# Kernel optimization log

Measured on AMD Instinct MI355X. Metric: run time of the kernel, lower is better.

Reference implementation:

```python
import jax
import jax.numpy as jnp
from jax import lax


D_MODEL = 2048
BATCH = 1
SEQ = 8192
DEPTH = 4

ML_HEADS = 4
ML_DIM = D_MODEL // 16
ML_WIDTH = ML_HEADS * ML_DIM
ML_CONV = 3
FORGET_BIAS_LO = 3.0
FORGET_BIAS_HI = 6.0
NEG_INIT = -1e30
RET_HEADS = 4
RET_QK = D_MODEL // 32
RET_V = D_MODEL // 16
RET_WIDTH = RET_HEADS * RET_V
RET_DECAY_BASE = 5.0
MLA_HEADS = 8
MLA_NOPE = D_MODEL // 16
ROPE_DIM = D_MODEL // 32
MLA_V = D_MODEL // 16
MLA_Q_RANK = D_MODEL // 4
MLA_KV_RANK = D_MODEL // 8
MLA_WIDTH = MLA_HEADS * MLA_V
MIX_WIDTH = ML_WIDTH + RET_WIDTH + MLA_WIDTH
IN_SIZES = (ML_WIDTH, ML_WIDTH, ML_WIDTH, ML_WIDTH, 4 * ML_HEADS,
            RET_HEADS * RET_QK, RET_HEADS * RET_QK, RET_WIDTH, RET_WIDTH,
            MLA_Q_RANK, MLA_KV_RANK, ROPE_DIM)
IN_WIDTH = sum(IN_SIZES)
D_FF = 4 * D_MODEL
CHUNK = 128
Q_BLOCK = 128
ROPE_THETA = 10000.0
EPS = 1e-6


def _split_points():
    pts, acc = [], 0
    for s in IN_SIZES[:-1]:
        acc += s
        pts.append(acc)
    return pts


def _rms(x, g):
    xf = x.astype(jnp.float32)
    y = xf * lax.rsqrt(jnp.mean(xf * xf, axis=-1, keepdims=True) + EPS)
    return (y * g.astype(jnp.float32)).astype(x.dtype)


def _head_rms(h, g):
    B, S, H, d = h.shape
    hf = h.astype(jnp.float32)
    y = hf * lax.rsqrt(jnp.mean(hf * hf, axis=-1, keepdims=True) + EPS)
    return y.reshape(B, S, H * d) * g.astype(jnp.float32)


def _rope_tables(positions):
    half = ROPE_DIM // 2
    inv = ROPE_THETA ** (-jnp.arange(half, dtype=jnp.float32) / half)
    ang = positions.astype(jnp.float32)[..., None] * inv
    return jnp.cos(ang)[:, :, None, :], jnp.sin(ang)[:, :, None, :]


def _apply_rope(x, cos, sin):
    x1, x2 = jnp.split(x.astype(jnp.float32), 2, axis=-1)
    return jnp.concatenate([x1 * cos - x2 * sin, x2 * cos + x1 * sin], axis=-1).astype(x.dtype)


def _centred_conv(x, w):
    K = w.shape[0]
    pad = K // 2
    S = x.shape[1]
    xp = jnp.pad(x, ((0, 0), (pad, pad), (0, 0)))
    return sum(xp[:, j:j + S] * w[j] for j in range(K))


def _mlstm_chunkwise(q, k, v, log_i, log_f):
    B, H, S, d = q.shape
    nc = S // CHUNK
    qc = (q * d ** -0.5).reshape(B, H, nc, CHUNK, d)
    kc = k.reshape(B, H, nc, CHUNK, d)
    vc = v.reshape(B, H, nc, CHUNK, d)
    lic = log_i.reshape(B, H, nc, CHUNK)
    b = jnp.cumsum(log_f.reshape(B, H, nc, CHUNK), axis=-1)
    b_last = b[..., -1]
    w_end = b_last[..., None] - b + lic
    m_loc = jnp.max(w_end, axis=-1)
    e_end = jnp.exp(w_end - m_loc[..., None])
    c_loc = jnp.einsum('bhnld,bhnle,bhnl->bhnde', kc, vc, e_end)
    n_loc = jnp.einsum('bhnld,bhnl->bhnd', kc, e_end)

    def step(carry, inp):
        c, n, m = carry
        c_l, n_l, m_l, b_l = inp
        m_new = jnp.maximum(b_l + m, m_l)
        a = jnp.exp(b_l + m - m_new)
        g = jnp.exp(m_l - m_new)
        c_new = a[..., None, None] * c + g[..., None, None] * c_l
        n_new = a[..., None] * n + g[..., None] * n_l
        return (c_new, n_new, m_new), (c, n, m)

    init = (jnp.zeros((B, H, d, d), jnp.float32), jnp.zeros((B, H, d), jnp.float32),
            jnp.full((B, H), NEG_INIT, jnp.float32))
    xs = (jnp.moveaxis(c_loc, 2, 0), jnp.moveaxis(n_loc, 2, 0),
          jnp.moveaxis(m_loc, 2, 0), jnp.moveaxis(b_last, 2, 0))
    _, (c_st, n_st, m_st) = lax.scan(step, init, xs)
    c_st = jnp.moveaxis(c_st, 0, 2)
    n_st = jnp.moveaxis(n_st, 0, 2)
    m_st = jnp.moveaxis(m_st, 0, 2)

    mask = jnp.tril(jnp.ones((CHUNK, CHUNK), dtype=bool))
    d_log = jnp.where(mask, b[..., :, None] - b[..., None, :] + lic[..., None, :], -jnp.inf)
    inter_log = b + m_st[..., None]
    m_t = jnp.maximum(jnp.max(d_log, axis=-1), inter_log)
    w_intra = jnp.exp(d_log - m_t[..., None])
    w_inter = jnp.exp(inter_log - m_t)
    s = jnp.einsum('bhnld,bhnsd->bhnls', qc, kc) * w_intra
    num = (jnp.einsum('bhnls,bhnse->bhnle', s, vc)
           + w_inter[..., None] * jnp.einsum('bhnld,bhnde->bhnle', qc, c_st))
    den = jnp.sum(s, axis=-1) + w_inter * jnp.einsum('bhnld,bhnd->bhnl', qc, n_st)
    h = num / jnp.maximum(jnp.abs(den), jnp.exp(-m_t))[..., None]
    return h.reshape(B, H, S, d)


def _retention_chunkwise(q, k, v, log_gamma):
    B, H, S, dk = q.shape
    dv = v.shape[-1]
    nc = S // CHUNK
    qc = q.reshape(B, H, nc, CHUNK, dk)
    kc = k.reshape(B, H, nc, CHUNK, dk)
    vc = v.reshape(B, H, nc, CHUNK, dv)
    idx = jnp.arange(CHUNK, dtype=jnp.float32)
    diff = idx[:, None] - idx[None, :]
    lower = diff >= 0
    decay = jnp.where(lower[None], jnp.exp(jnp.where(lower, diff, 0.0)[None] * log_gamma[:, None, None]), 0.0)
    scores = jnp.einsum('bhnld,bhnsd->bhnls', qc, kc) * decay[None, :, None]
    y_intra = jnp.einsum('bhnls,bhnse->bhnle', scores, vc)
    zeta = jnp.exp((CHUNK - 1.0 - idx)[None, :] * log_gamma[:, None])
    r_loc = jnp.einsum('bhnld,bhnle,hl->bhnde', kc, vc, zeta)
    chunk_decay = jnp.exp(CHUNK * log_gamma)[None, :, None, None]

    def step(r, r_l):
        return chunk_decay * r + r_l, r

    _, r_start = lax.scan(step, jnp.zeros((B, H, dk, dv), jnp.float32), jnp.moveaxis(r_loc, 2, 0))
    r_start = jnp.moveaxis(r_start, 0, 2)
    inner = jnp.exp((idx + 1.0)[None, :] * log_gamma[:, None])
    y_inter = jnp.einsum('bhnld,bhnde->bhnle', qc, r_start) * inner[None, :, None, :, None]
    return (y_intra + y_inter).reshape(B, H, S, dv)


def _mlstm_group(q, k, v, o, gates, b_gates, w_conv, g_out):
    B, S, _ = q.shape
    qk = jax.nn.silu(_centred_conv(jnp.concatenate([q, k], axis=-1), w_conv))
    q, k = jnp.split(qk, 2, axis=-1)

    def to_heads(t):
        return t.astype(jnp.float32).reshape(B, S, ML_HEADS, ML_DIM).transpose(0, 2, 1, 3)

    qh, kh, vh = to_heads(q), to_heads(k), to_heads(v)
    gp = (gates + b_gates).astype(jnp.float32).reshape(B, S, 4, ML_HEADS).transpose(2, 0, 3, 1)
    i_fwd, f_fwd, i_bwd, f_bwd = gp[0], gp[1], gp[2], gp[3]

    def flip(t):
        return jnp.flip(t, axis=2)

    h_fwd = _mlstm_chunkwise(qh, kh, vh, i_fwd, jax.nn.log_sigmoid(f_fwd))
    h_bwd = flip(_mlstm_chunkwise(flip(qh), flip(kh), flip(vh), flip(i_bwd), jax.nn.log_sigmoid(flip(f_bwd))))
    h = (h_fwd + h_bwd).transpose(0, 2, 1, 3)
    return (jax.nn.sigmoid(o.astype(jnp.float32)) * _head_rms(h, g_out)).astype(v.dtype)


def _retention_group(q, k, v, g, cos, sin, g_out):
    B, S, _ = q.shape
    qh = _apply_rope(q.reshape(B, S, RET_HEADS, RET_QK), cos, sin).astype(jnp.float32).transpose(0, 2, 1, 3)
    kh = (_apply_rope(k.reshape(B, S, RET_HEADS, RET_QK), cos, sin).astype(jnp.float32)
          * RET_QK ** -0.5).transpose(0, 2, 1, 3)
    vh = v.astype(jnp.float32).reshape(B, S, RET_HEADS, RET_V).transpose(0, 2, 1, 3)
    log_gamma = jnp.log1p(-jnp.exp2(-RET_DECAY_BASE - jnp.arange(RET_HEADS, dtype=jnp.float32)))

    def flip(t):
        return jnp.flip(t, axis=2)

    y = (_retention_chunkwise(qh, kh, vh, log_gamma)
         + flip(_retention_chunkwise(flip(qh), flip(kh), flip(vh), log_gamma[::-1])))
    y = y.transpose(0, 2, 1, 3)
    return (jax.nn.silu(g.astype(jnp.float32)) * _head_rms(y, g_out)).astype(v.dtype)


def _mla_group(c_q, c_kv, k_rope, cos, sin, g_q_norm, w_q_up, g_kv_norm, w_kv_up):
    B, S, _ = c_q.shape
    q = (_rms(c_q, g_q_norm) @ w_q_up).reshape(B, S, MLA_HEADS, MLA_NOPE + ROPE_DIM)
    q = jnp.concatenate([q[..., :MLA_NOPE], _apply_rope(q[..., MLA_NOPE:], cos, sin)], axis=-1)
    kv = (_rms(c_kv, g_kv_norm) @ w_kv_up).reshape(B, S, MLA_HEADS, MLA_NOPE + MLA_V)
    k_nope, v = kv[..., :MLA_NOPE], kv[..., MLA_NOPE:]
    k_r = _apply_rope(k_rope[:, :, None, :], cos, sin)
    k = jnp.concatenate([k_nope, jnp.broadcast_to(k_r, (B, S, MLA_HEADS, ROPE_DIM))], axis=-1)
    scale = (MLA_NOPE + ROPE_DIM) ** -0.5
    nb = S // Q_BLOCK
    q_blocks = q.reshape(B, nb, Q_BLOCK, MLA_HEADS, MLA_NOPE + ROPE_DIM).transpose(1, 0, 2, 3, 4)

    def attend(qb):
        s = jnp.einsum('bqhd,bkhd->bhqk', qb, k).astype(jnp.float32) * scale
        p = jax.nn.softmax(s, axis=-1)
        return jnp.einsum('bhqk,bkhd->bqhd', p.astype(v.dtype), v)

    o = lax.map(attend, q_blocks)
    return o.transpose(1, 0, 2, 3, 4).reshape(B, S, MLA_WIDTH)


def _mixer(h, cos, sin, w_in, b_gates, w_conv, g_ml_out, g_ret_out, g_q_norm, w_q_up,
           g_kv_norm, w_kv_up, w_out):
    proj = h @ w_in
    (ml_q, ml_k, ml_v, ml_o, ml_gates, r_q, r_k, r_v, r_g,
     c_q, c_kv, k_rope) = jnp.split(proj, _split_points(), axis=-1)
    y_ml = _mlstm_group(ml_q, ml_k, ml_v, ml_o, ml_gates, b_gates, w_conv, g_ml_out)
    y_ret = _retention_group(r_q, r_k, r_v, r_g, cos, sin, g_ret_out)
    y_mla = _mla_group(c_q, c_kv, k_rope, cos, sin, g_q_norm, w_q_up, g_kv_norm, w_kv_up)
    y = jnp.concatenate([y_ml.astype(h.dtype), y_ret.astype(h.dtype), y_mla.astype(h.dtype)], axis=-1)
    return y @ w_out


def setup_inputs(seed: int = 0) -> dict:
    key = jax.random.key(seed)
    ks = jax.random.split(key, 20)

    def nrm(k, shape, scale):
        return jax.random.normal(k, shape, jnp.float32) * scale

    def gain(k, shape):
        return 1.0 + 0.02 * jax.random.normal(k, shape, jnp.float32)

    x = nrm(ks[0], (BATCH, SEQ, D_MODEL), 1.0)
    positions = (jax.random.randint(ks[1], (BATCH, 1), 0, 1024, dtype=jnp.int32)
                 + jnp.arange(SEQ, dtype=jnp.int32)[None, :]).astype(jnp.int32)
    forget = jnp.linspace(FORGET_BIAS_LO, FORGET_BIAS_HI, ML_HEADS, dtype=jnp.float32)
    zeros = jnp.zeros((ML_HEADS,), jnp.float32)
    b_gates = jnp.concatenate([zeros, forget, zeros, forget])[None, :] + nrm(ks[2], (DEPTH, 4 * ML_HEADS), 0.1)
    return {
        'x': x,
        'positions': positions,
        'g_mix': gain(ks[3], (DEPTH, D_MODEL)),
        'w_in': nrm(ks[4], (DEPTH, D_MODEL, IN_WIDTH), D_MODEL ** -0.5),
        'b_gates': b_gates,
        'w_conv': nrm(ks[5], (DEPTH, ML_CONV, 2 * ML_WIDTH), ML_CONV ** -0.5),
        'g_ml_out': gain(ks[6], (DEPTH, ML_WIDTH)),
        'g_ret_out': gain(ks[7], (DEPTH, RET_WIDTH)),
        'g_q_norm': gain(ks[8], (DEPTH, MLA_Q_RANK)),
        'w_q_up': nrm(ks[9], (DEPTH, MLA_Q_RANK, MLA_HEADS * (MLA_NOPE + ROPE_DIM)), MLA_Q_RANK ** -0.5),
        'g_kv_norm': gain(ks[10], (DEPTH, MLA_KV_RANK)),
        'w_kv_up': nrm(ks[11], (DEPTH, MLA_KV_RANK, MLA_HEADS * (MLA_NOPE + MLA_V)), MLA_KV_RANK ** -0.5),
        'w_out': nrm(ks[12], (DEPTH, MIX_WIDTH, D_MODEL), MIX_WIDTH ** -0.5),
        'g_ffn': gain(ks[13], (DEPTH, D_MODEL)),
        'w_ff1': nrm(ks[14], (DEPTH, D_MODEL, D_FF), D_MODEL ** -0.5),
# ... rest of the reference not shown
```

## Files before the change

### kernel.hip

```cpp
#include <hip/hip_runtime.h>
#include <hip/hip_cooperative_groups.h>
#include <cstdio>
#include <cstdint>
namespace cg = cooperative_groups;

typedef unsigned short bf16_t;
typedef short bf16x8 __attribute__((ext_vector_type(8)));
typedef short s16x4 __attribute__((ext_vector_type(4)));
typedef float f32x4 __attribute__((ext_vector_type(4)));
typedef float f32x16 __attribute__((ext_vector_type(16)));
typedef unsigned u32x4 __attribute__((ext_vector_type(4)));
typedef unsigned u32x2 __attribute__((ext_vector_type(2)));
#define LAS __attribute__((address_space(3)))

constexpr int S_ = 8192, DM = 2048, NPROJ = 4432, NPROJP = 4608, DFF = 8192, NLAYER = 4;
constexpr float EPS_ = 1e-6f;
constexpr int LDS_BYTES = 147456;

constexpr int PC_MLQ = 0, PC_MLK = 512, PC_MLV = 1024, PC_MLO = 1536, PC_GATE = 2048, PC_RQ = 2064, PC_RK = 2320, PC_RV = 2576, PC_RG = 3088,
              PC_CQ = 3600, PC_CKV = 4112, PC_KR = 4368;

constexpr size_t SZ_WIN = (size_t)NPROJP * DM * 2, SZ_WQ = (size_t)1536 * 512 * 2, SZ_WKV = (size_t)2048 * 256 * 2, SZ_WOUT = (size_t)DM * DM * 2,
                 SZ_W1 = (size_t)DFF * DM * 2, SZ_W2 = (size_t)DM * DFF * 2;
constexpr size_t WO_IN = 0, WO_Q = WO_IN + SZ_WIN, WO_KV = WO_Q + SZ_WQ, WO_OUT = WO_KV + SZ_WKV, WO_1 = WO_OUT + SZ_WOUT, WO_2 = WO_1 + SZ_W1, SZ_WL = WO_2 + SZ_W2;
// ... 35 lines not shown
    const float* w_out; const float* g_ffn; const float* w_ff1; const float* w_ff2; const float* g_final;
    float* out; unsigned char* ws;
    int ph_lo, ph_hi;
};

__device__ __forceinline__ unsigned cvt_pk_bf16(float lo, float hi) { unsigned r; asm volatile("v_cvt_pk_bf16_f32 %0, %1, %2" : "=v"(r) : "v"(lo), "v"(hi)); return r; }
__device__ __forceinline__ int ltid() { int t = threadIdx.x; asm volatile("" : "+v"(t)); return t; }
__device__ __forceinline__ int lbid() { int t = blockIdx.x; asm volatile("" : "+s"(t)); return t; }
__device__ __forceinline__ float bf2f(bf16_t b) { return __uint_as_float(((unsigned)b) << 16); }
__device__ __forceinline__ float bflo(unsigned w) { return __uint_as_float(w << 16); }
__device__ __forceinline__ float bfhi(unsigned w) { return __uint_as_float(w & 0xffff0000u); }
__device__ __forceinline__ bf16_t f2bf(float f) { return (bf16_t)(cvt_pk_bf16(f, 0.f) & 0xffffu); }
__device__ __forceinline__ float wave_sum(float v) { for (int o = 32; o > 0; o >>= 1) v += __shfl_xor(v, o); return v; }
__device__ __forceinline__ float wave_max(float v) { for (int o = 32; o > 0; o >>= 1) v = fmaxf(v, __shfl_xor(v, o)); return v; }
__device__ __forceinline__ void unpack8(u32x4 w, float* f) { f[0] = bflo(w.x); f[1] = bfhi(w.x); f[2] = bflo(w.y); f[3] = bfhi(w.y); f[4] = bflo(w.z); f[5] = bfhi(w.z); f[6] = bflo(w.w); f[7] = bfhi(w.w); }
__device__ __forceinline__ u32x4 pack8(const float* f) { u32x4 w; w.x = cvt_pk_bf16(f[0], f[1]); w.y = cvt_pk_bf16(f[2], f[3]); w.z = cvt_pk_bf16(f[4], f[5]); w.w = cvt_pk_bf16(f[6], f[7]); return w; }


#define XB_TMO      128
#define XB_XCNT(j)  (256  + 64 * (j))
#define XB_XSUB(j)  (1280 + 64 * (j))
#define XB_XGEN(j)  (2304 + 64 * (j))
#define XB_TOP      3328
#define XB_TOPGEN   3392
#define XCD_BAR_WORDS 3456
#define XB_SPIN_CAP (1u << 18)

__device__ __forceinline__ unsigned xb_ld(unsigned* p)              { return __hip_atomic_load(p, __ATOMIC_RELAXED, __HIP_MEMORY_SCOPE_AGENT); }
__device__ __forceinline__ unsigned xb_add(unsigned* p, unsigned v) { return __hip_atomic_fetch_add(p, v, __ATOMIC_RELAXED, __HIP_MEMORY_SCOPE_AGENT); }
__device__ __forceinline__ unsigned xb_xcc_id() { return (unsigned)__builtin_amdgcn_s_getreg((3 << 11) | 20) & 0xFu; }
// ... 211 lines not shown
#pragma unroll
                for (int bj = 0; bj < 2; ++bj) { float o[8]; unpack8(old[ai][m][bj], o);
                    const f32x4 a0 = acc[ai][bj][m][0], a1 = acc[ai][bj][m][1];
                    float v[8] = {o[0] + a0[0], o[1] + a0[1], o[2] + a0[2], o[3] + a0[3], o[4] + a1[0], o[5] + a1[1], o[6] + a1[2], o[7] + a1[3]};
#pragma unroll
                    for (int k = 0; k < 8; ++k) part += v[k] * v[k];
                    *(u32x4*)(hp + bj * HALF) = pack8(v); }
                part += __shfl_xor(part, 16); part += __shfl_xor(part, 32);
                if (fq == 0) atomicAdd(ssq + row, (unsigned long long)(part * 1048576.f)); }
    }
};
struct EpiQup {
    static constexpr bool PERM = true, PRE = false;
    __device__ __forceinline__ unsigned long long prefetch(int, int) const { return 0ull; }
    __device__ __forceinline__ void stash(unsigned long long, LAS unsigned char*, int, int) const {}
    bf16_t* Q; const float* rc; const float* rs;
    __device__ __forceinline__ void operator()(const f32x4 (&acc)[2][2][4][2], const Unit& u, int wr, int wc, int fr, int fq, LAS unsigned char* lds, int par, int npm, int tid) const {
        const int row0 = u.pm * BM + wr * 64 + fr;
        if (u.pn < 4) {
            bf16_t* d0 = Q + ((size_t)(u.pn * 2) * S_ + row0) * 192 + wc * 32 + 8 * fq;
#pragma unroll
            for (int ai = 0; ai < 2; ++ai)
#pragma unroll
                for (int m = 0; m < 4; ++m)
#pragma unroll
                    for (int bj = 0; bj < 2; ++bj) { const f32x4 v0 = acc[ai][bj][m][0], v1 = acc[ai][bj][m][1];
                        u32x4 w; w.x = cvt_pk_bf16(v0[0], v0[1]); w.y = cvt_pk_bf16(v0[2], v0[3]); w.z = cvt_pk_bf16(v1[0], v1[1]); w.w = cvt_pk_bf16(v1[2], v1[3]);
                        *(u32x4*)(d0 + (size_t)(ai * HALF + m * 16) * 192 + (size_t)bj * S_ * 192) = w; }
        } else {
            const int jj0 = (wc & 1) * 32 + 8 * fq, j0 = jj0 >> 1;
            bf16_t* d0 = Q + ((size_t)((u.pn - 4) * 4 + (wc >> 1)) * S_ + row0) * 192 + 128 + jj0;
            const float* c0 = rc + (size_t)row0 * 32 + j0; const float* s0 = rs + (size_t)row0 * 32 + j0;
            f32x4 cv[2][4], sv[2][4];
#pragma unroll
            for (int ai = 0; ai < 2; ++ai)
#pragma unroll
                for (int m = 0; m < 4; ++m) { const int ro = ai * HALF + m * 16; cv[ai][m] = *(const f32x4*)(c0 + ro * 32); sv[ai][m] = *(const f32x4*)(s0 + ro * 32); }
#pragma unroll
            for (int ai = 0; ai < 2; ++ai)
#pragma unroll
                for (int m = 0; m < 4; ++m) { const int ro = ai * HALF + m * 16; const f32x4 c = cv[ai][m], s = sv[ai][m];
#pragma unroll
                    for (int bj = 0; bj < 2; ++bj) { const f32x4 v0 = acc[ai][bj][m][0], v1 = acc[ai][bj][m][1];
                        u32x4 w;
                        w.x = cvt_pk_bf16(v0[0] * c[0] - v0[1] * s[0], v0[1] * c[0] + v0[0] * s[0]);
                        w.y = cvt_pk_bf16(v0[2] * c[1] - v0[3] * s[1], v0[3] * c[1] + v0[2] * s[1]);
                        w.z = cvt_pk_bf16(v1[0] * c[2] - v1[1] * s[2], v1[1] * c[2] + v1[0] * s[2]);
                        w.w = cvt_pk_bf16(v1[2] * c[3] - v1[3] * s[3], v1[3] * c[3] + v1[2] * s[3]);
                        *(u32x4*)(d0 + (size_t)ro * 192 + (size_t)bj * 2 * S_ * 192) = w; } }
        }
    }
};
struct EpiKVup {
    static constexpr bool PERM = true, PRE = false;
    __device__ __forceinline__ unsigned long long prefetch(int, int) const { return 0ull; }
    __device__ __forceinline__ void stash(unsigned long long, LAS unsigned char*, int, int) const {}
    bf16_t* Kb; bf16_t* Vb;
    template <int LD> __device__ __forceinline__ void put(const f32x4 (&acc)[2][2][4][2], bf16_t* d0) const {
#pragma unroll
        for (int ai = 0; ai < 2; ++ai)
#pragma unroll
            for (int m = 0; m < 4; ++m)
#pragma unroll
                for (int bj = 0; bj < 2; ++bj) { const f32x4 v0 = acc[ai][bj][m][0], v1 = acc[ai][bj][m][1];
                    u32x4 w; w.x = cvt_pk_bf16(v0[0], v0[1]); w.y = cvt_pk_bf16(v0[2], v0[3]); w.z = cvt_pk_bf16(v1[0], v1[1]); w.w = cvt_pk_bf16(v1[2], v1[3]);
                    *(u32x4*)(d0 + (size_t)(ai * HALF + m * 16) * LD + (size_t)bj * S_ * LD) = w; }
    }
    __device__ __forceinline__ void operator()(const f32x4 (&acc)[2][2][4][2], const Unit& u, int wr, int wc, int fr, int fq, LAS unsigned char* lds, int par, int npm, int tid) const {
        const int row0 = u.pm * BM + wr * 64 + fr;
        if (u.pn < 4) put<192>(acc, Kb + ((size_t)(u.pn * 2) * S_ + row0) * 192 + wc * 32 + 8 * fq);
        else put<128>(acc, Vb + ((size_t)((u.pn - 4) * 2) * S_ + row0) * 128 + wc * 32 + 8 * fq);
    }
};
}

namespace att {
constexpr int DQ = 192, DV = 128, NW = 8, QBLK = 32, KVBLK = 64;
constexpr float SCALE = 0.07216878364870322f;
constexpr float THR = 8.f;
#ifndef ATT_SDEPTH
#define ATT_SDEPTH 1
#endif
constexpr int SDEPTH = ATT_SDEPTH;
#ifndef ATT_NQREG
#define ATT_NQREG 12
#endif
constexpr int NQREG = ATT_NQREG;
constexpr int LDQ = 192, LDKK = 192, LDVV = 128, LDO = 2048;
constexpr int SHM_V = KVBLK * DV * 2, SHM_K = KVBLK * 400, SHM_QR = 2 * SHM_V + 2 * SHM_K + NW * 64 * 4, SHM_ATTN = SHM_QR + NW * (12 - NQREG) * 64 * 16;
#define KSWZ(row, colB) ((row) * 400 + (colB))
#define SBAR() __builtin_amdgcn_sched_barrier(0)
__device__ __forceinline__ int crow(int r, int hi) { return (r & 3) + 8 * (r >> 2) + 4 * hi; }
__device__ __forceinline__ void partialSM(f32x16& p0, f32x16& p1, float& m_reg, float& mn, float& alpha) {
  constexpr float C = SCALE * 1.4426950408889634f;
  float pmax = p0[0]; for (int r = 1; r < 16; ++r) pmax = fmaxf(pmax, p0[r]); for (int r = 0; r < 16; ++r) pmax = fmaxf(pmax, p1[r]);
  { auto rr = __builtin_amdgcn_permlane32_swap(__float_as_uint(pmax), __float_as_uint(pmax), false, false);
    pmax = fmaxf(__uint_as_float(rr[0]), __uint_as_float(rr[1])); }
  if (__builtin_expect(__all(pmax - m_reg <= THR / SCALE), 1)) { mn = m_reg; alpha = 1.f; }
  else { mn = fmaxf(m_reg, pmax); alpha = __builtin_amdgcn_exp2f((m_reg - mn) * C); m_reg = mn; }
  float mnC = -mn * C;
  for (int r = 0; r < 16; ++r) p0[r] = fmaf(p0[r], C, mnC); for (int r = 0; r < 16; ++r) p1[r] = fmaf(p1[r], C, mnC);
  for (int r = 0; r < 16; ++r) p0[r] = __builtin_amdgcn_exp2f(p0[r]);
}
__device__ __forceinline__ void finishSM(f32x16& p0, f32x16& p1, float alpha, float& l_reg, bf16x8& pa0, bf16x8& pa1, bf16x8& pa2, bf16x8& pa3) {
  for (int r = 0; r < 16; ++r) p1[r] = __builtin_amdgcn_exp2f(p1[r]);
  float ps = 0; for (int r = 0; r < 16; ++r) ps += p0[r]; for (int r = 0; r < 16; ++r) ps += p1[r];
  { auto rr = __builtin_amdgcn_permlane32_swap(__float_as_uint(ps), __float_as_uint(ps), false, false);
    ps = __uint_as_float(rr[0]) + __uint_as_float(rr[1]); }
  l_reg = l_reg * alpha + ps;
#define PK4(P, BASE, OUT) do { unsigned a0 = cvt_pk_bf16(P[BASE + 0], P[BASE + 1]), a1 = cvt_pk_bf16(P[BASE + 2], P[BASE + 3]);   \
    unsigned b0 = cvt_pk_bf16(P[BASE + 4], P[BASE + 5]), b1 = cvt_pk_bf16(P[BASE + 6], P[BASE + 7]);                              \
    auto r0 = __builtin_amdgcn_permlane32_swap(a0, b0, false, false); auto r1 = __builtin_amdgcn_permlane32_swap(a1, b1, false, false); \
    u32x4 w = {r0[0], r1[0], r0[1], r1[1]}; OUT = *reinterpret_cast<bf16x8*>(&w); } while (0)
  PK4(p0, 0, pa0); PK4(p0, 8, pa1); PK4(p1, 0, pa2); PK4(p1, 8, pa3);
#undef PK4
}
__device__ __forceinline__ void qkt(f32x16& p0, f32x16& p1, const bf16_t* Ks, const bf16x8* qr, const bf16x8* qrl, int r32, int hi) {
  p0 = f32x16{}; p1 = f32x16{};
#pragma unroll
  for (int d0 = 0; d0 < 12; ++d0) { int cb = (d0 * 16 + hi * 8) * 2;
    bf16x8 b0 = *reinterpret_cast<const bf16x8*>((const char*)Ks + KSWZ(r32, cb));
    bf16x8 b1 = *reinterpret_cast<const bf16x8*>((const char*)Ks + KSWZ(32 + r32, cb));
    const bf16x8 qv = d0 < NQREG ? qr[d0 < NQREG ? d0 : 0] : qrl[(d0 - NQREG) * 64];
    p0 = __builtin_amdgcn_mfma_f32_32x32x16_bf16(b0, qv, p0, 0, 0, 0);
    p1 = __builtin_amdgcn_mfma_f32_32x32x16_bf16(b1, qv, p1, 0, 0, 0); }
}
__device__ __forceinline__ int v_st(int k, int c) { const int kk = (k & ~0xC) | ((k & 4) << 1) | ((k & 8) >> 1); return ((kk >> 3) * 4 + (c >> 5)) * 512 + ((kk & 7) * 32 + (c & 31)) * 2; }
__device__ __forceinline__ int v_rd_base(int lane) { return ((lane & 3) << 3) | (((lane >> 2) & 3) << 6) | (((lane >> 4) & 1) << 5) | (((lane >> 5) & 1) << 8); }
constexpr int v_rd_off(int d0, int ks, int half) { return d0 * 512 + ks * 4096 + half * 2048; }
template <int OFF> __device__ __forceinline__ s16x4 tr_read(int vb) {
  s16x4 r; asm volatile("ds_read_b64_tr_b16 %0, %1 offset:%2" : "=&v"(r) : "v"(vb), "i"(OFF) : "memory"); return r;
}
template <int D0> __device__ __forceinline__ void pv_one(f32x16& od, int vb, bf16x8 pa0, bf16x8 pa1, bf16x8 pa2, bf16x8 pa3) {
  const s16x4 l0 = tr_read<v_rd_off(D0, 0, 0)>(vb), h0 = tr_read<v_rd_off(D0, 0, 1)>(vb), l1 = tr_read<v_rd_off(D0, 1, 0)>(vb), h1 = tr_read<v_rd_off(D0, 1, 1)>(vb);
  const s16x4 l2 = tr_read<v_rd_off(D0, 2, 0)>(vb), h2 = tr_read<v_rd_off(D0, 2, 1)>(vb), l3 = tr_read<v_rd_off(D0, 3, 0)>(vb), h3 = tr_read<v_rd_off(D0, 3, 1)>(vb);
  asm volatile("s_waitcnt lgkmcnt(0)" ::: "memory"); SBAR();
#define PK(L, H) (bf16x8){L[0], L[1], L[2], L[3], H[0], H[1], H[2], H[3]}
  od = __builtin_amdgcn_mfma_f32_32x32x16_bf16(pa0, PK(l0, h0), od, 0, 0, 0);
  od = __builtin_amdgcn_mfma_f32_32x32x16_bf16(pa1, PK(l1, h1), od, 0, 0, 0);
  od = __builtin_amdgcn_mfma_f32_32x32x16_bf16(pa2, PK(l2, h2), od, 0, 0, 0);
  od = __builtin_amdgcn_mfma_f32_32x32x16_bf16(pa3, PK(l3, h3), od, 0, 0, 0);
#undef PK
}
__device__ __forceinline__ void pv_d0(f32x16* o, int vb, bf16x8 pa0, bf16x8 pa1, bf16x8 pa2, bf16x8 pa3) {
  pv_one<0>(o[0], vb, pa0, pa1, pa2, pa3); pv_one<1>(o[1], vb, pa0, pa1, pa2, pa3); pv_one<2>(o[2], vb, pa0, pa1, pa2, pa3); pv_one<3>(o[3], vb, pa0, pa1, pa2, pa3);
}
__device__ __forceinline__ void attn_body(const bf16_t* __restrict__ Qb, const bf16_t* __restrict__ Kh, const bf16_t* __restrict__ Vh,
                                          bf16_t* __restrict__ Ob, int seq, char* lds) {
  const int tid = ltid(), wid = tid >> 6, lane = tid & 63, r32 = lane & 31, hi = lane >> 5;
  bf16_t* V_lds = (bf16_t*)lds; bf16_t* K_lds = (bf16_t*)(lds + 2 * SHM_V);
  float* ws = (float*)(lds + 2 * SHM_V + 2 * SHM_K) + wid * 64; float* li_l = ws; float* al_l = ws + 32;
  float m_reg = -1e30f, l_reg = 0; f32x16 o[4] = {}; bf16x8 qr[NQREG];
  const bf16_t* Qw = Qb + (long)(wid * QBLK + r32) * LDQ + hi * 8;
  bf16x8* qrl = (bf16x8*)(lds + SHM_QR) + wid * ((12 - NQREG) * 64) + lane;
#pragma unroll
  for (int d0 = 0; d0 < NQREG; ++d0) qr[d0] = *reinterpret_cast<const bf16x8*>(Qw + d0 * 16);
#pragma unroll
  for (int d0 = NQREG; d0 < 12; ++d0) qrl[(d0 - NQREG) * 64] = *reinterpret_cast<const bf16x8*>(Qw + d0 * 16);
  const int sr = tid >> 4, sc = (tid & 15) * 8, vst0 = v_st(sr, sc), vst1 = v_st(32 + sr, sc);
  const int kc0 = tid, kc1 = tid + 512, kc2 = tid + 1024;
  const int kr0 = kc0 / 24, kr1 = kc1 / 24, kr2 = kc2 / 24, ke0 = (kc0 % 24) * 8, ke1 = (kc1 % 24) * 8, ke2 = (kc2 % 24) * 8;
  const int kw0 = KSWZ(kr0, ke0 * 2), kw1 = KSWZ(kr1, ke1 * 2), kw2 = KSWZ(kr2, ke2 * 2);
  const int vb0 = (int)(uintptr_t)V_lds + v_rd_base(lane);
  struct { bf16x8 vs0, vs1, ks0, ks1, ks2; } sr_[SDEPTH];
#define SLOAD(i, k0) do { sr_[i].vs0 = *(const bf16x8*)(&Vh[(long)((k0) + sr) * LDVV + sc]); sr_[i].vs1 = *(const bf16x8*)(&Vh[(long)((k0) + 32 + sr) * LDVV + sc]); \
    { const char* kt_ = (const char*)Kh + (size_t)(k0) * 384; sr_[i].ks0 = *(const bf16x8*)(kt_ + tid * 16); sr_[i].ks1 = *(const bf16x8*)(kt_ + 8192 + tid * 16); \
    sr_[i].ks2 = *(const bf16x8*)(kt_ + 16384 + tid * 16); } } while (0)
#define SWRITE(b, i) do { *(bf16x8*)((char*)V_lds + (b) * SHM_V + vst0) = sr_[i].vs0;          \
    *(bf16x8*)((char*)V_lds + (b) * SHM_V + vst1) = sr_[i].vs1;               \
    *(bf16x8*)((char*)K_lds + (b) * SHM_K + kw0) = sr_[i].ks0;                       \
    *(bf16x8*)((char*)K_lds + (b) * SHM_K + kw1) = sr_[i].ks1;                       \
    *(bf16x8*)((char*)K_lds + (b) * SHM_K + kw2) = sr_[i].ks2; } while (0)
#define SWAIT() do { if constexpr (SDEPTH == 2) asm volatile("s_waitcnt vmcnt(5)" ::: "memory"); else asm volatile("s_waitcnt vmcnt(0)" ::: "memory"); } while (0)
#define RESC(a) do { if (__any((a) < 1.f)) { if (hi == 0) al_l[r32] = (a); asm volatile("s_waitcnt lgkmcnt(0)" ::: "memory"); \
    for (int d = 0; d < 4; ++d) for (int r = 0; r < 16; ++r) o[d][r] *= al_l[crow(r, hi)]; } } while (0)
  f32x16 pA0, pA1, pB0, pB1; float mnA, mnB, alA, alB; bf16x8 pa0, pa1, pa2, pa3; const int NT = seq / KVBLK;
  constexpr int SE = 0, SO = SDEPTH - 1;
  SLOAD(SE, 0); asm volatile("s_waitcnt vmcnt(0)" ::: "memory"); SWRITE(0, SE); __syncthreads();
  qkt(pA0, pA1, K_lds, qr, qrl, r32, hi); partialSM(pA0, pA1, m_reg, mnA, alA);
  SLOAD(SO, KVBLK); if constexpr (SDEPTH == 2) { if (2 < NT) SLOAD(SE, 2 * KVBLK); }
  SWAIT(); SWRITE(1, SO); __syncthreads();
  for (int j = 1; j + 1 < NT; j += 2) {
    SBAR(); qkt(pB0, pB1, (bf16_t*)((char*)K_lds + SHM_K), qr, qrl, r32, hi);
    finishSM(pA0, pA1, alA, l_reg, pa0, pa1, pa2, pa3); SBAR();
    SLOAD(SO, (j + SDEPTH) * KVBLK); SBAR();
    pv_d0(o, vb0, pa0, pa1, pa2, pa3); partialSM(pB0, pB1, m_reg, mnB, alB);
    __syncthreads(); SWAIT(); SWRITE(0, SE);
    RESC(alB); __syncthreads();
    SBAR(); qkt(pA0, pA1, K_lds, qr, qrl, r32, hi);
    finishSM(pB0, pB1, alB, l_reg, pa0, pa1, pa2, pa3); SBAR();
    if (SDEPTH == 1 || j + 3 < NT) SLOAD(SE, (j + 1 + SDEPTH) * KVBLK); SBAR();
    pv_d0(o, vb0 + (int)SHM_V, pa0, pa1, pa2, pa3); partialSM(pA0, pA1, m_reg, mnA, alA);
    __syncthreads(); SWAIT(); SWRITE(1, SO);
    RESC(alA); __syncthreads();
  }
  SBAR(); qkt(pB0, pB1, (bf16_t*)((char*)K_lds + SHM_K), qr, qrl, r32, hi);
  finishSM(pA0, pA1, alA, l_reg, pa0, pa1, pa2, pa3); SBAR();
  pv_d0(o, vb0, pa0, pa1, pa2, pa3); partialSM(pB0, pB1, m_reg, mnB, alB);
  __syncthreads(); RESC(alB);
  finishSM(pB0, pB1, alB, l_reg, pa0, pa1, pa2, pa3); SBAR();
  pv_d0(o, vb0 + (int)SHM_V, pa0, pa1, pa2, pa3);
  if (hi == 0) li_l[r32] = l_reg; asm volatile("s_waitcnt lgkmcnt(0)" ::: "memory");
  float rli[16];
#pragma unroll
  for (int r = 0; r < 16; ++r) rli[r] = __builtin_amdgcn_rcpf(li_l[crow(r, hi)]);
  bf16_t* Ow = Ob + (long)(wid * QBLK) * LDO;
#pragma unroll
  for (int r = 0; r < 16; ++r) { int orow = crow(r, hi);
    for (int d0 = 0; d0 < 4; ++d0) Ow[(long)orow * LDO + d0 * 32 + r32] = f2bf(o[d0][r] * rli[r]); }
  asm volatile("s_waitcnt vmcnt(0)" ::: "memory");
  __syncthreads();
// ... 487 lines not shown
            bf16_t* d = B.RQK + (size_t)s * 512 + tensor * 256 + head * 64 + j0; *(u32x2*)d = a; *(u32x2*)(d + 32) = b2; }
        { float f[8]; unpack8(cqv, f); float g4[4] = {bflo(ckvv.x), bfhi(ckvv.x), bflo(ckvv.y), bfhi(ckvv.y)};
            float ssq = 0.f, ssk = g4[0] * g4[0] + g4[1] * g4[1] + g4[2] * g4[2] + g4[3] * g4[3];
#pragma unroll
            for (int i = 0; i < 8; ++i) ssq += f[i] * f[i];
#pragma unroll
            for (int o = 32; o > 0; o >>= 1) { ssq += __shfl_xor(ssq, o); ssk += __shfl_xor(ssk, o); }
            const float rstd = rsqrtf(ssq * (1.f / 512.f) + EPS_), rstk = rsqrtf(ssk * (1.f / 256.f) + EPS_);
#pragma unroll
            for (int i = 0; i < 8; ++i) f[i] = f[i] * rstd * gq[lane * 8 + i];
            *(u32x4*)(B.CQN + (size_t)s * 512 + lane * 8) = pack8(f);
#pragma unroll
            for (int i = 0; i < 4; ++i) g4[i] = g4[i] * rstk * gkv[lane * 4 + i];
            u32x2 o; o.x = cvt_pk_bf16(g4[0], g4[1]); o.y = cvt_pk_bf16(g4[2], g4[3]); *(u32x2*)(B.CKVN + (size_t)s * 256 + lane * 4) = o; }
        if (lane < 32) { const float x1 = bf2f(kr1), x2 = bf2f(kr2);
            const unsigned w = cvt_pk_bf16(x1 * krc - x2 * krs, x2 * krc + x1 * krs);
#pragma unroll
            for (int h = 0; h < 8; ++h) *(unsigned*)(B.K + ((size_t)h * S_ + s) * 192 + 128 + 2 * lane) = w; }
        if (lane < 16) { float v = bf2f(gt) + bgl;
            if ((lane >> 2) & 1) v = fminf(v, 0.f) - log1pf(__expf(-fabsf(v)));
            B.G[(size_t)s * 16 + lane] = v; }
    }
}

constexpr int NSUB = 8;
constexpr int NPHASE = 2 + NLAYER * NSUB;
__global__ void __launch_bounds__(512) mega_fwd(Params p) {
    extern __shared__ __attribute__((aligned(16))) unsigned char lds_raw[];
    LAS unsigned char* lds = (LAS unsigned char*)lds_raw;
    cg::grid_group grid = cg::this_grid();
    const int G = gridDim.x;
    volatile LAS unsigned* xst = (volatile LAS unsigned*)(lds + LDS_BYTES - 16);
    if (threadIdx.x == 0) { xst[0] = 0u; xst[1] = 0u; }
// ... 9 lines not shown
        B.CKVN = (bf16_t*)(ws + OFF_CKVN); B.CST = (bf16_t*)(ws + OFF_CST); B.RST = (bf16_t*)(ws + OFF_RST); B.PROJ = (bf16_t*)(ws + OFF_PROJ);
        B.Q = (bf16_t*)(ws + OFF_Q); B.K = (bf16_t*)(ws + OFF_K); B.V = (bf16_t*)(ws + OFF_V); B.ACT = (bf16_t*)(ws + OFF_ACT);
        B.X = (float*)(ws + OFF_X); B.RC = (float*)(ws + OFF_ROPE); B.RS = B.RC + S_ * 32; B.G = (float*)(ws + OFF_G); B.CLOC = (float*)(ws + OFF_CLOC);
        B.NLOC = (float*)(ws + OFF_NLOC); B.NST = (float*)(ws + OFF_NST); B.MLOC = (float*)(ws + OFF_MLOC); B.BLAST = (float*)(ws + OFF_BLAST); B.MST = (float*)(ws + OFF_MST);
        B.RLOC = (float*)(ws + OFF_RLOC); B.Wl = nullptr;
        unsigned long long* ssqa = (unsigned long long*)(ws + OFF_SSQA); unsigned long long* ssqb = (unsigned long long*)(ws + OFF_SSQB);
        if (ph == 0) { convert_phase(p, lds); continue; }
        if (ph == NPHASE - 1) { final_phase(B.H, p.g_final, p.out); continue; }
        const int l = (ph - 1) / NSUB, sub = (ph - 1) % NSUB;
        unsigned char* Wl = ws + OFF_W + (size_t)l * SZ_WL;
        pg8::StaticOrder so;
        switch (sub) {
        case 0: { so.init(S_, NPROJP - 512, G, bx, 6, 2); pg8::Gemm g{B.H, (const bf16_t*)(Wl + WO_IN), S_, NPROJP, DM}; pg8::EpiBf16<0> e{B.PROJ, NPROJP, ssqa}; pg8::gemm_phase(lds, g, so, e); } break;
        case 1: prep_phase(p, B, l); break;
        case 2: {
            if (bx < 192) { so.init(S_, 1536, 192, bx); pg8::Gemm g{B.CQN, (const bf16_t*)(Wl + WO_Q), S_, 1536, 512}; pg8::EpiQup e{B.Q, B.RC, B.RS}; pg8::gemm_phase(lds, g, so, e); }
            else { so.init(S_, 512, 64, bx - 192, 0, 6); pg8::Gemm g{B.H, (const bf16_t*)(Wl + WO_IN), S_, NPROJP, DM}; pg8::EpiBf16<0> e{B.PROJ, NPROJP, ssqa}; pg8::gemm_phase(lds, g, so, e); }
            { so.init(S_, 2048, G, bx); pg8::Gemm g{B.CKVN, (const bf16_t*)(Wl + WO_KV), S_, 2048, 256}; pg8::EpiKVup e{B.K, B.V}; pg8::gemm_phase(lds, g, so, e); }
            if (bx < 192) for (int it = bx; it < 1024; it += 192) { if (it < 512) mlstm_local(B, it, lds); else ret_local(B, it - 512, lds); }
        } break;
        case 3: { scan_phase(B);
            for (int i = bx * 512 + ltid(); i < S_; i += G * 512) { ssqa[i] = 0ull; ssqb[i] = 0ull; } } break;
        case 4: {
            for (int it = bx; it < 256; it += G) mlstm_out(B, p.g_ml_out + l * 512, it, lds);
            for (int it = bx; it < 256; it += G) ret_out(B, p.g_ret_out + l * 512, it, lds);
            for (int it = bx; it < 256; it += G) { const int h = it & 7, qb = it >> 3;
                att::attn_body(B.Q + ((size_t)h * S_ + qb * 256) * 192, B.K + (size_t)h * S_ * 192, B.V + (size_t)h * S_ * 128,
                               B.Y + (size_t)(qb * 256) * DM + 1024 + h * 128, S_, (char*)lds_raw); }
        } break;
        case 5: { so.init(S_, DM, G, bx); pg8::Gemm g{B.Y, (const bf16_t*)(Wl + WO_OUT), S_, DM, DM};
 pg8::EpiResid e{B.H, ssqb, DM}; pg8::gemm_phase(lds, g, so, e); } break;
        case 6: { so.init(S_, DFF, G, bx); pg8::Gemm g{B.H, (const bf16_t*)(Wl + WO_1), S_, DFF, DM}; pg8::EpiBf16<1> e{B.ACT, DFF, ssqb}; pg8::gemm_phase(lds, g, so, e); } break;
        case 7: { so.init(S_, DM, G, bx); pg8::Gemm g{B.ACT, (const bf16_t*)(Wl + WO_2), S_, DM, DFF};
            pg8::EpiResid e{B.H, ssqa, DM}; pg8::gemm_phase(lds, g, so, e); } break;
        }
    }
}

#ifndef MK_MULTI
#define MK_MULTI 0
#endif
extern "C" void kernel_launch(void* const* d_in, const int* in_sizes, int n_in, void* d_out, int out_size, void* d_ws, size_t ws_size, hipStream_t stream) {
// ... 27 lines not shown
```

Measured before the change: 5.129 ms.

## Store MLA Q and K in FP8 and use FP8 MFMA for attention scores

```diff
diff --git a/kernel.hip b/kernel.hip
--- a/kernel.hip
+++ b/kernel.hip
@@ -73,6 +73,10 @@
 __device__ __forceinline__ float wave_sum(float v) { for (int o = 32; o > 0; o >>= 1) v += __shfl_xor(v, o); return v; }
 __device__ __forceinline__ float wave_max(float v) { for (int o = 32; o > 0; o >>= 1) v = fmaxf(v, __shfl_xor(v, o)); return v; }
 __device__ __forceinline__ void unpack8(u32x4 w, float* f) { f[0] = bflo(w.x); f[1] = bfhi(w.x); f[2] = bflo(w.y); f[3] = bfhi(w.y); f[4] = bflo(w.z); f[5] = bfhi(w.z); f[6] = bflo(w.w); f[7] = bfhi(w.w); }
+__device__ __forceinline__ u32x2 pack8_fp8(const float* f) { int a = 0, b = 0;
+    a = __builtin_amdgcn_cvt_pk_fp8_f32(f[0], f[1], a, false); a = __builtin_amdgcn_cvt_pk_fp8_f32(f[2], f[3], a, true);
+    b = __builtin_amdgcn_cvt_pk_fp8_f32(f[4], f[5], b, false); b = __builtin_amdgcn_cvt_pk_fp8_f32(f[6], f[7], b, true);
+    u32x2 w; w.x = (unsigned)a; w.y = (unsigned)b; return w; }
 __device__ __forceinline__ u32x4 pack8(const float* f) { u32x4 w; w.x = cvt_pk_bf16(f[0], f[1]); w.y = cvt_pk_bf16(f[2], f[3]); w.z = cvt_pk_bf16(f[4], f[5]); w.w = cvt_pk_bf16(f[6], f[7]); return w; }
 
 
@@ -314,22 +318,22 @@
     static constexpr bool PERM = true, PRE = false;
     __device__ __forceinline__ unsigned long long prefetch(int, int) const { return 0ull; }
     __device__ __forceinline__ void stash(unsigned long long, LAS unsigned char*, int, int) const {}
-    bf16_t* Q; const float* rc; const float* rs;
+    unsigned char* Q; const float* rc; const float* rs;
     __device__ __forceinline__ void operator()(const f32x4 (&acc)[2][2][4][2], const Unit& u, int wr, int wc, int fr, int fq, LAS unsigned char* lds, int par, int npm, int tid) const {
         const int row0 = u.pm * BM + wr * 64 + fr;
         if (u.pn < 4) {
-            bf16_t* d0 = Q + ((size_t)(u.pn * 2) * S_ + row0) * 192 + wc * 32 + 8 * fq;
+            unsigned char* d0 = Q + ((size_t)(u.pn * 2) * S_ + row0) * 192 + wc * 32 + 8 * fq;
 #pragma unroll
             for (int ai = 0; ai < 2; ++ai)
 #pragma unroll
                 for (int m = 0; m < 4; ++m)
 #pragma unroll
                     for (int bj = 0; bj < 2; ++bj) { const f32x4 v0 = acc[ai][bj][m][0], v1 = acc[ai][bj][m][1];
-                        u32x4 w; w.x = cvt_pk_bf16(v0[0], v0[1]); w.y = cvt_pk_bf16(v0[2], v0[3]); w.z = cvt_pk_bf16(v1[0], v1[1]); w.w = cvt_pk_bf16(v1[2], v1[3]);
-                        *(u32x4*)(d0 + (size_t)(ai * HALF + m * 16) * 192 + (size_t)bj * S_ * 192) = w; }
+                        const float f[8] = {v0[0], v0[1], v0[2], v0[3], v1[0], v1[1], v1[2], v1[3]};
+                        *(u32x2*)(d0 + (size_t)(ai * HALF + m * 16) * 192 + (size_t)bj * S_ * 192) = pack8_fp8(f); }
         } else {
             const int jj0 = (wc & 1) * 32 + 8 * fq, j0 = jj0 >> 1;
-            bf16_t* d0 = Q + ((size_t)((u.pn - 4) * 4 + (wc >> 1)) * S_ + row0) * 192 + 128 + jj0;
+            unsigned char* d0 = Q + ((size_t)((u.pn - 4) * 4 + (wc >> 1)) * S_ + row0) * 192 + 128 + jj0;
             const float* c0 = rc + (size_t)row0 * 32 + j0; const float* s0 = rs + (size_t)row0 * 32 + j0;
             f32x4 cv[2][4], sv[2][4];
 #pragma unroll
@@ -342,12 +346,9 @@
                 for (int m = 0; m < 4; ++m) { const int ro = ai * HALF + m * 16; const f32x4 c = cv[ai][m], s = sv[ai][m];
 #pragma unroll
                     for (int bj = 0; bj < 2; ++bj) { const f32x4 v0 = acc[ai][bj][m][0], v1 = acc[ai][bj][m][1];
-                        u32x4 w;
-                        w.x = cvt_pk_bf16(v0[0] * c[0] - v0[1] * s[0], v0[1] * c[0] + v0[0] * s[0]);
-                        w.y = cvt_pk_bf16(v0[2] * c[1] - v0[3] * s[1], v0[3] * c[1] + v0[2] * s[1]);
-                        w.z = cvt_pk_bf16(v1[0] * c[2] - v1[1] * s[2], v1[1] * c[2] + v1[0] * s[2]);
-                        w.w = cvt_pk_bf16(v1[2] * c[3] - v1[3] * s[3], v1[3] * c[3] + v1[2] * s[3]);
-                        *(u32x4*)(d0 + (size_t)ro * 192 + (size_t)bj * 2 * S_ * 192) = w; } }
+                        const float f[8] = {v0[0] * c[0] - v0[1] * s[0], v0[1] * c[0] + v0[0] * s[0], v0[2] * c[1] - v0[3] * s[1], v0[3] * c[1] + v0[2] * s[1],
+                                            v1[0] * c[2] - v1[1] * s[2], v1[1] * c[2] + v1[0] * s[2], v1[2] * c[3] - v1[3] * s[3], v1[3] * c[3] + v1[2] * s[3]};
+                        *(u32x2*)(d0 + (size_t)ro * 192 + (size_t)bj * 2 * S_ * 192) = pack8_fp8(f); } }
         }
     }
 };
@@ -355,7 +356,7 @@
     static constexpr bool PERM = true, PRE = false;
     __device__ __forceinline__ unsigned long long prefetch(int, int) const { return 0ull; }
     __device__ __forceinline__ void stash(unsigned long long, LAS unsigned char*, int, int) const {}
-    bf16_t* Kb; bf16_t* Vb;
+    unsigned char* Kb; bf16_t* Vb;
     template <int LD> __device__ __forceinline__ void put(const f32x4 (&acc)[2][2][4][2], bf16_t* d0) const {
 #pragma unroll
         for (int ai = 0; ai < 2; ++ai)
@@ -368,7 +369,15 @@
     }
     __device__ __forceinline__ void operator()(const f32x4 (&acc)[2][2][4][2], const Unit& u, int wr, int wc, int fr, int fq, LAS unsigned char* lds, int par, int npm, int tid) const {
         const int row0 = u.pm * BM + wr * 64 + fr;
-        if (u.pn < 4) put<192>(acc, Kb + ((size_t)(u.pn * 2) * S_ + row0) * 192 + wc * 32 + 8 * fq);
+        if (u.pn < 4) { unsigned char* d0 = Kb + ((size_t)(u.pn * 2) * S_ + row0) * 192 + wc * 32 + 8 * fq;
+#pragma unroll
+            for (int ai = 0; ai < 2; ++ai)
+#pragma unroll
+                for (int m = 0; m < 4; ++m)
+#pragma unroll
+                    for (int bj = 0; bj < 2; ++bj) { const f32x4 v0 = acc[ai][bj][m][0], v1 = acc[ai][bj][m][1];
+                        const float f[8] = {v0[0], v0[1], v0[2], v0[3], v1[0], v1[1], v1[2], v1[3]};
+                        *(u32x2*)(d0 + (size_t)(ai * HALF + m * 16) * 192 + (size_t)bj * S_ * 192) = pack8_fp8(f); } }
         else put<128>(acc, Vb + ((size_t)((u.pn - 4) * 2) * S_ + row0) * 128 + wc * 32 + 8 * fq);
     }
 };
@@ -387,8 +396,8 @@
 #endif
 constexpr int NQREG = ATT_NQREG;
 constexpr int LDQ = 192, LDKK = 192, LDVV = 128, LDO = 2048;
-constexpr int SHM_V = KVBLK * DV * 2, SHM_K = KVBLK * 400, SHM_QR = 2 * SHM_V + 2 * SHM_K + NW * 64 * 4, SHM_ATTN = SHM_QR + NW * (12 - NQREG) * 64 * 16;
-#define KSWZ(row, colB) ((row) * 400 + (colB))
+constexpr int SHM_V = KVBLK * DV * 2, SHM_K = KVBLK * 200, SHM_QR = 2 * SHM_V + 2 * SHM_K + NW * 64 * 4, SHM_ATTN = SHM_QR + NW * (12 - NQREG) * 64 * 16;
+#define KSWZ(row, colB) ((row) * 200 + (colB))
 #define SBAR() __builtin_amdgcn_sched_barrier(0)
 __device__ __forceinline__ int crow(int r, int hi) { return (r & 3) + 8 * (r >> 2) + 4 * hi; }
 __device__ __forceinline__ void partialSM(f32x16& p0, f32x16& p1, float& m_reg, float& mn, float& alpha) {
@@ -415,15 +424,14 @@
   PK4(p0, 0, pa0); PK4(p0, 8, pa1); PK4(p1, 0, pa2); PK4(p1, 8, pa3);
 #undef PK4
 }
-__device__ __forceinline__ void qkt(f32x16& p0, f32x16& p1, const bf16_t* Ks, const bf16x8* qr, const bf16x8* qrl, int r32, int hi) {
+__device__ __forceinline__ void qkt(f32x16& p0, f32x16& p1, const unsigned char* Ks, const long* qr, int r32, int hi) {
   p0 = f32x16{}; p1 = f32x16{};
 #pragma unroll
-  for (int d0 = 0; d0 < 12; ++d0) { int cb = (d0 * 16 + hi * 8) * 2;
-    bf16x8 b0 = *reinterpret_cast<const bf16x8*>((const char*)Ks + KSWZ(r32, cb));
-    bf16x8 b1 = *reinterpret_cast<const bf16x8*>((const char*)Ks + KSWZ(32 + r32, cb));
-    const bf16x8 qv = d0 < NQREG ? qr[d0 < NQREG ? d0 : 0] : qrl[(d0 - NQREG) * 64];
-    p0 = __builtin_amdgcn_mfma_f32_32x32x16_bf16(b0, qv, p0, 0, 0, 0);
-    p1 = __builtin_amdgcn_mfma_f32_32x32x16_bf16(b1, qv, p1, 0, 0, 0); }
+  for (int d0 = 0; d0 < 12; ++d0) { const int cb = d0 * 16 + hi * 8;
+    const long b0 = *reinterpret_cast<const long*>(Ks + KSWZ(r32, cb));
+    const long b1 = *reinterpret_cast<const long*>(Ks + KSWZ(32 + r32, cb));
+    p0 = __builtin_amdgcn_mfma_f32_32x32x16_fp8_fp8(b0, qr[d0], p0, 0, 0, 0);
+    p1 = __builtin_amdgcn_mfma_f32_32x32x16_fp8_fp8(b1, qr[d0], p1, 0, 0, 0); }
 }
 __device__ __forceinline__ int v_st(int k, int c) { const int kk = (k & ~0xC) | ((k & 4) << 1) | ((k & 8) >> 1); return ((kk >> 3) * 4 + (c >> 5)) * 512 + ((kk & 7) * 32 + (c & 31)) * 2; }
 __device__ __forceinline__ int v_rd_base(int lane) { return ((lane & 3) << 3) | (((lane >> 2) & 3) << 6) | (((lane >> 4) & 1) << 5) | (((lane >> 5) & 1) << 8); }
@@ -445,56 +453,51 @@
 __device__ __forceinline__ void pv_d0(f32x16* o, int vb, bf16x8 pa0, bf16x8 pa1, bf16x8 pa2, bf16x8 pa3) {
   pv_one<0>(o[0], vb, pa0, pa1, pa2, pa3); pv_one<1>(o[1], vb, pa0, pa1, pa2, pa3); pv_one<2>(o[2], vb, pa0, pa1, pa2, pa3); pv_one<3>(o[3], vb, pa0, pa1, pa2, pa3);
 }
-__device__ __forceinline__ void attn_body(const bf16_t* __restrict__ Qb, const bf16_t* __restrict__ Kh, const bf16_t* __restrict__ Vh,
+__device__ __forceinline__ void attn_body(const unsigned char* __restrict__ Qb, const unsigned char* __restrict__ Kh, const bf16_t* __restrict__ Vh,
                                           bf16_t* __restrict__ Ob, int seq, char* lds) {
   const int tid = ltid(), wid = tid >> 6, lane = tid & 63, r32 = lane & 31, hi = lane >> 5;
-  bf16_t* V_lds = (bf16_t*)lds; bf16_t* K_lds = (bf16_t*)(lds + 2 * SHM_V);
+  bf16_t* V_lds = (bf16_t*)lds; unsigned char* K_lds = (unsigned char*)(lds + 2 * SHM_V);
   float* ws = (float*)(lds + 2 * SHM_V + 2 * SHM_K) + wid * 64; float* li_l = ws; float* al_l = ws + 32;
-  float m_reg = -1e30f, l_reg = 0; f32x16 o[4] = {}; bf16x8 qr[NQREG];
-  const bf16_t* Qw = Qb + (long)(wid * QBLK + r32) * LDQ + hi * 8;
-  bf16x8* qrl = (bf16x8*)(lds + SHM_QR) + wid * ((12 - NQREG) * 64) + lane;
-#pragma unroll
-  for (int d0 = 0; d0 < NQREG; ++d0) qr[d0] = *reinterpret_cast<const bf16x8*>(Qw + d0 * 16);
-#pragma unroll
-  for (int d0 = NQREG; d0 < 12; ++d0) qrl[(d0 - NQREG) * 64] = *reinterpret_cast<const bf16x8*>(Qw + d0 * 16);
+  float m_reg = -1e30f, l_reg = 0; f32x16 o[4] = {}; long qr[12];
+  const unsigned char* Qw = Qb + (long)(wid * QBLK + r32) * 192 + hi * 8;
+#pragma unroll
+  for (int d0 = 0; d0 < 12; ++d0) qr[d0] = *reinterpret_cast<const long*>(Qw + d0 * 16);
   const int sr = tid >> 4, sc = (tid & 15) * 8, vst0 = v_st(sr, sc), vst1 = v_st(32 + sr, sc);
-  const int kc0 = tid, kc1 = tid + 512, kc2 = tid + 1024;
-  const int kr0 = kc0 / 24, kr1 = kc1 / 24, kr2 = kc2 / 24, ke0 = (kc0 % 24) * 8, ke1 = (kc1 % 24) * 8, ke2 = (kc2 % 24) * 8;
-  const int kw0 = KSWZ(kr0, ke0 * 2), kw1 = KSWZ(kr1, ke1 * 2), kw2 = KSWZ(kr2, ke2 * 2);
+  const int kw0 = KSWZ(tid / 12, (tid % 12) * 16), kw1 = KSWZ((tid + 512) / 12, ((tid + 512) % 12) * 16);
+  const bool k2 = tid < 256;
   const int vb0 = (int)(uintptr_t)V_lds + v_rd_base(lane);
-  struct { bf16x8 vs0, vs1, ks0, ks1, ks2; } sr_[SDEPTH];
+  struct { bf16x8 vs0, vs1; u32x4 ks0, ks1; } sr_[SDEPTH];
 #define SLOAD(i, k0) do { sr_[i].vs0 = *(const bf16x8*)(&Vh[(long)((k0) + sr) * LDVV + sc]); sr_[i].vs1 = *(const bf16x8*)(&Vh[(long)((k0) + 32 + sr) * LDVV + sc]); \
-    { const char* kt_ = (const char*)Kh + (size_t)(k0) * 384; sr_[i].ks0 = *(const bf16x8*)(kt_ + tid * 16); sr_[i].ks1 = *(const bf16x8*)(kt_ + 8192 + tid * 16); \
-    sr_[i].ks2 = *(const bf16x8*)(kt_ + 16384 + tid * 16); } } while (0)
+    { const unsigned char* kt_ = Kh + (size_t)(k0) * 192; sr_[i].ks0 = *(const u32x4*)(kt_ + tid * 16); if (k2) sr_[i].ks1 = *(const u32x4*)(kt_ + 8192 + tid * 16); } } while (0)
 #define SWRITE(b, i) do { *(bf16x8*)((char*)V_lds + (b) * SHM_V + vst0) = sr_[i].vs0;          \
     *(bf16x8*)((char*)V_lds + (b) * SHM_V + vst1) = sr_[i].vs1;               \
-    *(bf16x8*)((char*)K_lds + (b) * SHM_K + kw0) = sr_[i].ks0;                       \
-    *(bf16x8*)((char*)K_lds + (b) * SHM_K + kw1) = sr_[i].ks1;                       \
-    *(bf16x8*)((char*)K_lds + (b) * SHM_K + kw2) = sr_[i].ks2; } while (0)
+    { unsigned char* kd_ = K_lds + (b) * SHM_K; u32x2 lo_ = {sr_[i].ks0.x, sr_[i].ks0.y}, hi_ = {sr_[i].ks0.z, sr_[i].ks0.w}; \
+      *(u32x2*)(kd_ + kw0) = lo_; *(u32x2*)(kd_ + kw0 + 8) = hi_; \
+      if (k2) { u32x2 lo2_ = {sr_[i].ks1.x, sr_[i].ks1.y}, hi2_ = {sr_[i].ks1.z, sr_[i].ks1.w}; *(u32x2*)(kd_ + kw1) = lo2_; *(u32x2*)(kd_ + kw1 + 8) = hi2_; } } } while (0)
 #define SWAIT() do { if constexpr (SDEPTH == 2) asm volatile("s_waitcnt vmcnt(5)" ::: "memory"); else asm volatile("s_waitcnt vmcnt(0)" ::: "memory"); } while (0)
 #define RESC(a) do { if (__any((a) < 1.f)) { if (hi == 0) al_l[r32] = (a); asm volatile("s_waitcnt lgkmcnt(0)" ::: "memory"); \
     for (int d = 0; d < 4; ++d) for (int r = 0; r < 16; ++r) o[d][r] *= al_l[crow(r, hi)]; } } while (0)
   f32x16 pA0, pA1, pB0, pB1; float mnA, mnB, alA, alB; bf16x8 pa0, pa1, pa2, pa3; const int NT = seq / KVBLK;
   constexpr int SE = 0, SO = SDEPTH - 1;
   SLOAD(SE, 0); asm volatile("s_waitcnt vmcnt(0)" ::: "memory"); SWRITE(0, SE); __syncthreads();
-  qkt(pA0, pA1, K_lds, qr, qrl, r32, hi); partialSM(pA0, pA1, m_reg, mnA, alA);
+  qkt(pA0, pA1, K_lds, qr, r32, hi); partialSM(pA0, pA1, m_reg, mnA, alA);
   SLOAD(SO, KVBLK); if constexpr (SDEPTH == 2) { if (2 < NT) SLOAD(SE, 2 * KVBLK); }
   SWAIT(); SWRITE(1, SO); __syncthreads();
   for (int j = 1; j + 1 < NT; j += 2) {
-    SBAR(); qkt(pB0, pB1, (bf16_t*)((char*)K_lds + SHM_K), qr, qrl, r32, hi);
+    SBAR(); qkt(pB0, pB1, K_lds + SHM_K, qr, r32, hi);
     finishSM(pA0, pA1, alA, l_reg, pa0, pa1, pa2, pa3); SBAR();
     SLOAD(SO, (j + SDEPTH) * KVBLK); SBAR();
     pv_d0(o, vb0, pa0, pa1, pa2, pa3); partialSM(pB0, pB1, m_reg, mnB, alB);
     __syncthreads(); SWAIT(); SWRITE(0, SE);
     RESC(alB); __syncthreads();
-    SBAR(); qkt(pA0, pA1, K_lds, qr, qrl, r32, hi);
+    SBAR(); qkt(pA0, pA1, K_lds, qr, r32, hi);
     finishSM(pB0, pB1, alB, l_reg, pa0, pa1, pa2, pa3); SBAR();
     if (SDEPTH == 1 || j + 3 < NT) SLOAD(SE, (j + 1 + SDEPTH) * KVBLK); SBAR();
     pv_d0(o, vb0 + (int)SHM_V, pa0, pa1, pa2, pa3); partialSM(pA0, pA1, m_reg, mnA, alA);
     __syncthreads(); SWAIT(); SWRITE(1, SO);
     RESC(alA); __syncthreads();
   }
-  SBAR(); qkt(pB0, pB1, (bf16_t*)((char*)K_lds + SHM_K), qr, qrl, r32, hi);
+  SBAR(); qkt(pB0, pB1, K_lds + SHM_K, qr, r32, hi);
   finishSM(pA0, pA1, alA, l_reg, pa0, pa1, pa2, pa3); SBAR();
   pv_d0(o, vb0, pa0, pa1, pa2, pa3); partialSM(pB0, pB1, m_reg, mnB, alB);
   __syncthreads(); RESC(alB);
@@ -1012,9 +1015,9 @@
             for (int i = 0; i < 4; ++i) g4[i] = g4[i] * rstk * gkv[lane * 4 + i];
             u32x2 o; o.x = cvt_pk_bf16(g4[0], g4[1]); o.y = cvt_pk_bf16(g4[2], g4[3]); *(u32x2*)(B.CKVN + (size_t)s * 256 + lane * 4) = o; }
         if (lane < 32) { const float x1 = bf2f(kr1), x2 = bf2f(kr2);
-            const unsigned w = cvt_pk_bf16(x1 * krc - x2 * krs, x2 * krc + x1 * krs);
-#pragma unroll
-            for (int h = 0; h < 8; ++h) *(unsigned*)(B.K + ((size_t)h * S_ + s) * 192 + 128 + 2 * lane) = w; }
+            const unsigned short w = (unsigned short)(__builtin_amdgcn_cvt_pk_fp8_f32(x1 * krc - x2 * krs, x2 * krc + x1 * krs, 0, false) & 0xffff);
+#pragma unroll
+            for (int h = 0; h < 8; ++h) *(unsigned short*)((unsigned char*)B.K + ((size_t)h * S_ + s) * 192 + 128 + 2 * lane) = w; }
         if (lane < 16) { float v = bf2f(gt) + bgl;
             if ((lane >> 2) & 1) v = fminf(v, 0.f) - log1pf(__expf(-fabsf(v)));
             B.G[(size_t)s * 16 + lane] = v; }
@@ -1054,9 +1057,9 @@
         case 0: { so.init(S_, NPROJP - 512, G, bx, 6, 2); pg8::Gemm g{B.H, (const bf16_t*)(Wl + WO_IN), S_, NPROJP, DM}; pg8::EpiBf16<0> e{B.PROJ, NPROJP, ssqa}; pg8::gemm_phase(lds, g, so, e); } break;
         case 1: prep_phase(p, B, l); break;
         case 2: {
-            if (bx < 192) { so.init(S_, 1536, 192, bx); pg8::Gemm g{B.CQN, (const bf16_t*)(Wl + WO_Q), S_, 1536, 512}; pg8::EpiQup e{B.Q, B.RC, B.RS}; pg8::gemm_phase(lds, g, so, e); }
+            if (bx < 192) { so.init(S_, 1536, 192, bx); pg8::Gemm g{B.CQN, (const bf16_t*)(Wl + WO_Q), S_, 1536, 512}; pg8::EpiQup e{(unsigned char*)B.Q, B.RC, B.RS}; pg8::gemm_phase(lds, g, so, e); }
             else { so.init(S_, 512, 64, bx - 192, 0, 6); pg8::Gemm g{B.H, (const bf16_t*)(Wl + WO_IN), S_, NPROJP, DM}; pg8::EpiBf16<0> e{B.PROJ, NPROJP, ssqa}; pg8::gemm_phase(lds, g, so, e); }
-            { so.init(S_, 2048, G, bx); pg8::Gemm g{B.CKVN, (const bf16_t*)(Wl + WO_KV), S_, 2048, 256}; pg8::EpiKVup e{B.K, B.V}; pg8::gemm_phase(lds, g, so, e); }
+            { so.init(S_, 2048, G, bx); pg8::Gemm g{B.CKVN, (const bf16_t*)(Wl + WO_KV), S_, 2048, 256}; pg8::EpiKVup e{(unsigned char*)B.K, B.V}; pg8::gemm_phase(lds, g, so, e); }
             if (bx < 192) for (int it = bx; it < 1024; it += 192) { if (it < 512) mlstm_local(B, it, lds); else ret_local(B, it - 512, lds); }
         } break;
         case 3: { scan_phase(B);
@@ -1065,7 +1068,7 @@
             for (int it = bx; it < 256; it += G) mlstm_out(B, p.g_ml_out + l * 512, it, lds);
             for (int it = bx; it < 256; it += G) ret_out(B, p.g_ret_out + l * 512, it, lds);
             for (int it = bx; it < 256; it += G) { const int h = it & 7, qb = it >> 3;
-                att::attn_body(B.Q + ((size_t)h * S_ + qb * 256) * 192, B.K + (size_t)h * S_ * 192, B.V + (size_t)h * S_ * 128,
+                att::attn_body((const unsigned char*)B.Q + ((size_t)h * S_ + qb * 256) * 192, (const unsigned char*)B.K + (size_t)h * S_ * 192, B.V + (size_t)h * S_ * 128,
                                B.Y + (size_t)(qb * 256) * DM + 1024 + h * 128, S_, (char*)lds_raw); }
         } break;
         case 5: { so.init(S_, DM, G, bx); pg8::Gemm g{B.Y, (const bf16_t*)(Wl + WO_OUT), S_, DM, DM};
```

Result: faster. 4.959 ms (-3.3%).
